# Kernel optimization log

Hardware: AMD Instinct MI355X
Metric: run time of the kernel (lower is better)

## Reference

```python
"""Hybrid bidirectional encoder trunk (Hymba-style parallel head groups).

Each layer: RMSNorm -> one combined input projection whose columns are split
between a multi-head latent attention group (low-rank q / kv compression plus a
decoupled shared rotary key, DeepSeek-V3 style) and a grouped-query attention
group (per-head RMS-normalised q/k, 2-D axial rotary over a GRID_W-wide token
grid, Flux / Qwen-Image style). Both groups attend bidirectionally over all
positions, swept in 128-query blocks. Each group output is RMS-normalised, the
two are concatenated and sent through one output projection, then added to the
residual. A squared-ReLU MLP follows (pre-RMSNorm, residual add). 16 learned
meta tokens are prepended before layer 0 and dropped after the final RMSNorm.

Inputs:  x_prompt (BATCH, SEQ, D_MODEL), x_sample (DEC_BATCH, DEC_SEQ, D_MODEL)
Outputs: (y_prompt (BATCH, SEQ, D_MODEL), y_sample (DEC_BATCH, DEC_SEQ, D_MODEL))
"""
import jax, jax.numpy as jnp
from jax import lax
import numpy as np

D_MODEL = 1024
BATCH = 2
SEQ = 16384
DEPTH = 2
DEC_BATCH = 4
DEC_SEQ = 8192

N_META = 16
GRID_W = 64
Q_BLOCK = 128
ROPE_THETA = 10000.0
NORM_EPS = 1e-6

MLA_HEADS = 8
MLA_Q_LORA = 384
MLA_KV_LORA = 256
MLA_NOPE = 64
MLA_ROPE = 32
MLA_V = 64
MLA_QK = MLA_NOPE + MLA_ROPE
MLA_OUT = MLA_HEADS * MLA_V

GQA_HEADS = 8
GQA_KV_HEADS = 2
GQA_GROUP = GQA_HEADS // GQA_KV_HEADS
GQA_HEAD_DIM = 64
GQA_AXIS_DIM = GQA_HEAD_DIM // 2
GQA_OUT = GQA_HEADS * GQA_HEAD_DIM

MIX_WIDTH = MLA_OUT + GQA_OUT
D_FF = 4 * D_MODEL

IN_SIZES = (MLA_Q_LORA, MLA_KV_LORA, MLA_ROPE,
            GQA_HEADS * GQA_HEAD_DIM, GQA_KV_HEADS * GQA_HEAD_DIM, GQA_KV_HEADS * GQA_HEAD_DIM)
IN_COLS = sum(IN_SIZES)
IN_OFFSETS = tuple(int(v) for v in np.cumsum(IN_SIZES)[:-1])


def rms_norm(x, g):
    xf = x.astype(jnp.float32)
    y = xf * lax.rsqrt(jnp.mean(xf * xf, axis=-1, keepdims=True) + NORM_EPS)
    return (y * g.astype(jnp.float32)).astype(x.dtype)


def inv_freq(dim):
    return 1.0 / (ROPE_THETA ** (jnp.arange(0, dim, 2, dtype=jnp.float32) / dim))


def cos_sin(ang):
    a = jnp.concatenate([ang, ang], axis=-1)
    return jnp.cos(a), jnp.sin(a)


def apply_rope(x, cos, sin):
    half = x.shape[-1] // 2
    x1, x2 = x[..., :half], x[..., half:]
    rot = jnp.concatenate([-x2, x1], axis=-1)
    c = cos[None, :, None, :].astype(x.dtype)
    s = sin[None, :, None, :].astype(x.dtype)
    return x * c + rot * s


def apply_axial_rope(x, row_cs, col_cs):
    xr = apply_rope(x[..., :GQA_AXIS_DIM], *row_cs)
    xc = apply_rope(x[..., GQA_AXIS_DIM:], *col_cs)
    return jnp.concatenate([xr, xc], axis=-1)


def block_attention(q, k, v, scale):
    """Bidirectional softmax attention over all keys, 128-query blocks.
    q: (B, L, Hk, G, D); k: (B, L, Hk, D); v: (B, L, Hk, Dv) -> (B, L, Hk, G, Dv).
    The N_META leading meta queries form their own leading block."""
    B, L, Hk, G, D = q.shape
    n = L - N_META
    nb = n // Q_BLOCK

    def attend(qb):
        s = jnp.einsum('bqhgd,bkhd->bhgqk', qb, k).astype(jnp.float32) * scale
        p = jax.nn.softmax(s, axis=-1).astype(v.dtype)
        return jnp.einsum('bhgqk,bkhe->bqhge', p, v)

    o_meta = attend(q[:, :N_META])
    qr = q[:, N_META:].reshape(B, nb, Q_BLOCK, Hk, G, D)
    qr = jnp.moveaxis(qr, 1, 0)
    o_real = lax.map(attend, qr)
    o_real = jnp.moveaxis(o_real, 0, 1).reshape(B, n, Hk, G, v.shape[-1])
    return jnp.concatenate([o_meta, o_real], axis=1)


def encoder_layer(x, mla_cs, row_cs, col_cs, attn_norm_g, w_in, q_a_norm_g, w_q_b,
                  kv_a_norm_g, w_kv_b, gqa_q_norm_g, gqa_k_norm_g, mla_out_norm_g,
                  gqa_out_norm_g, w_out, mlp_norm_g, w_up, w_down):
    B, L, _ = x.shape
    h = rms_norm(x, attn_norm_g)
    proj = h @ w_in
    c_q, c_kv, k_rope, gq, gk, gv = jnp.split(proj, IN_OFFSETS, axis=-1)

    q = (rms_norm(c_q, q_a_norm_g) @ w_q_b).reshape(B, L, MLA_HEADS, MLA_QK)
    q_pe = apply_rope(q[..., MLA_NOPE:], *mla_cs)
    q_mla = jnp.concatenate([q[..., :MLA_NOPE], q_pe], axis=-1)[:, :, :, None, :]
    kv = (rms_norm(c_kv, kv_a_norm_g) @ w_kv_b).reshape(B, L, MLA_HEADS, MLA_NOPE + MLA_V)
    k_nope, v_mla = kv[..., :MLA_NOPE], kv[..., MLA_NOPE:]
    k_pe = apply_rope(k_rope[:, :, None, :], *mla_cs)
    k_mla = jnp.concatenate(
        [k_nope, jnp.broadcast_to(k_pe, (B, L, MLA_HEADS, MLA_ROPE))], axis=-1)
    o_mla = block_attention(q_mla, k_mla, v_mla, MLA_QK ** -0.5).reshape(B, L, MLA_OUT)

    gq = rms_norm(gq.reshape(B, L, GQA_HEADS, GQA_HEAD_DIM), gqa_q_norm_g)
    gk = rms_norm(gk.reshape(B, L, GQA_KV_HEADS, GQA_HEAD_DIM), gqa_k_norm_g)
    gv = gv.reshape(B, L, GQA_KV_HEADS, GQA_HEAD_DIM)
    gq = apply_axial_rope(gq, row_cs, col_cs).reshape(B, L, GQA_KV_HEADS, GQA_GROUP, GQA_HEAD_DIM)
    gk = apply_axial_rope(gk, row_cs, col_cs)
    o_gqa = block_attention(gq, gk, gv, GQA_HEAD_DIM ** -0.5).reshape(B, L, GQA_OUT)

    mixed = jnp.concatenate([rms_norm(o_mla, mla_out_norm_g),
                             rms_norm(o_gqa, gqa_out_norm_g)], axis=-1) @ w_out
    x = x + mixed

    u = rms_norm(x, mlp_norm_g) @ w_up
    return x + jnp.square(jax.nn.relu(u)) @ w_down


def run_trunk(x, meta_tokens, attn_norm_g, w_in, q_a_norm_g, w_q_b, kv_a_norm_g, w_kv_b,
              gqa_q_norm_g, gqa_k_norm_g, mla_out_norm_g, gqa_out_norm_g, w_out,
              mlp_norm_g, w_up, w_down, final_norm_g):
    B, n, _ = x.shape
    L = n + N_META
    meta = jnp.broadcast_to(meta_tokens.astype(x.dtype)[None], (B, N_META, D_MODEL))
    h = jnp.concatenate([meta, x], axis=1)

    pos = jnp.arange(L, dtype=jnp.float32)
    mla_cs = cos_sin(pos[:, None] * inv_freq(MLA_ROPE)[None, :])

    rows_n = n // GRID_W
    t_rows = jnp.repeat(jnp.arange(rows_n, dtype=jnp.float32), GRID_W)
    t_cols = jnp.tile(jnp.arange(GRID_W, dtype=jnp.float32), rows_n)
    zeros = jnp.zeros((N_META,), jnp.float32)
    f_ax = inv_freq(GQA_AXIS_DIM)
    row_cs = cos_sin(jnp.concatenate([zeros, t_rows])[:, None] * f_ax[None, :])
    col_cs = cos_sin(jnp.concatenate([zeros, t_cols])[:, None] * f_ax[None, :])

    for l in range(DEPTH):
        h = encoder_layer(h, mla_cs, row_cs, col_cs, attn_norm_g[l], w_in[l], q_a_norm_g[l],
                          w_q_b[l], kv_a_norm_g[l], w_kv_b[l], gqa_q_norm_g[l],
                          gqa_k_norm_g[l], mla_out_norm_g[l], gqa_out_norm_g[l], w_out[l],
                          mlp_norm_g[l], w_up[l], w_down[l])
    h = rms_norm(h, final_norm_g)
    return h[:, N_META:]


def setup_inputs(seed: int = 0) -> dict:
    key = jax.random.key(seed)
    ks = jax.random.split(key, 20)
    f32 = jnp.float32

    def w(k, shape, fan_in):
        return jax.random.normal(k, shape, f32) * (fan_in ** -0.5)

    def gain(k, shape):
        return 1.0 + 0.1 * jax.random.normal(k, shape, f32)

    return {
        "x_prompt": jax.random.normal(ks[0], (BATCH, SEQ, D_MODEL), f32),
        "x_sample": jax.random.normal(ks[1], (DEC_BATCH, DEC_SEQ, D_MODEL), f32),
        "meta_tokens": jax.random.normal(ks[2], (N_META, D_MODEL), f32),
        "attn_norm_g": gain(ks[3], (DEPTH, D_MODEL)),
        "w_in": w(ks[4], (DEPTH, D_MODEL, IN_COLS), D_MODEL),
        "q_a_norm_g": gain(ks[5], (DEPTH, MLA_Q_LORA)),
        "w_q_b": w(ks[6], (DEPTH, MLA_Q_LORA, MLA_HEADS * MLA_QK), MLA_Q_LORA),
        "kv_a_norm_g": gain(ks[7], (DEPTH, MLA_KV_LORA)),
        "w_kv_b": w(ks[8], (DEPTH, MLA_KV_LORA, MLA_HEADS * (MLA_NOPE + MLA_V)), MLA_KV_LORA),
        "gqa_q_norm_g": gain(ks[9], (DEPTH, GQA_HEAD_DIM)),
        "gqa_k_norm_g": gain(ks[10], (DEPTH, GQA_HEAD_DIM)),
        "mla_out_norm_g": gain(ks[11], (DEPTH, MLA_OUT)),
        "gqa_out_norm_g": gain(ks[12], (DEPTH, GQA_OUT)),
        "w_out": w(ks[13], (DEPTH, MIX_WIDTH, D_MODEL), MIX_WIDTH),
        "mlp_norm_g": gain(ks[14], (DEPTH, D_MODEL)),
        "w_up": w(ks[15], (DEPTH, D_MODEL, D_FF), D_MODEL),
        "w_down": w(ks[16], (DEPTH, D_FF, D_MODEL), D_FF),
        "final_norm_g": gain(ks[17], (D_MODEL,)),
    }


def reference(x_prompt, x_sample, meta_tokens, attn_norm_g, w_in, q_a_norm_g, w_q_b,
              kv_a_norm_g, w_kv_b, gqa_q_norm_g, gqa_k_norm_g, mla_out_norm_g,
              gqa_out_norm_g, w_out, mlp_norm_g, w_up, w_down, final_norm_g):
    y_prompt = run_trunk(x_prompt, meta_tokens, attn_norm_g, w_in, q_a_norm_g, w_q_b,
                         kv_a_norm_g, w_kv_b, gqa_q_norm_g, gqa_k_norm_g, mla_out_norm_g,
                         gqa_out_norm_g, w_out, mlp_norm_g, w_up, w_down, final_norm_g)
    y_sample = run_trunk(x_sample, meta_tokens, attn_norm_g, w_in, q_a_norm_g, w_q_b,
                         kv_a_norm_g, w_kv_b, gqa_q_norm_g, gqa_k_norm_g, mla_out_norm_g,
                         gqa_out_norm_g, w_out, mlp_norm_g, w_up, w_down, final_norm_g)
    return (y_prompt, y_sample)
```

## Files before the change

### kernel.hip

```cpp
#include <hip/hip_runtime.h>
#include <hip/hip_cooperative_groups.h>
#include <stdint.h>
#include <cstdio>
namespace cg = cooperative_groups;

#ifndef PROBE_MASK
#define PROBE_MASK 0
#endif
#ifndef MK_MULTI
#define MK_MULTI 0
#endif

typedef unsigned short u16;
typedef short bf16x8 __attribute__((ext_vector_type(8)));
typedef float f32x16 __attribute__((ext_vector_type(16)));
typedef unsigned u32x4 __attribute__((ext_vector_type(4)));
typedef unsigned u32x2 __attribute__((ext_vector_type(2)));
typedef float f32x2v __attribute__((ext_vector_type(2)));
typedef __bf16 bf16x2v __attribute__((ext_vector_type(2)));
#define DI __device__ __forceinline__
#define WAVE_LDS_FENCE() asm volatile("s_waitcnt lgkmcnt(0)" ::: "memory")
#define MFMA(a, b, c) __builtin_amdgcn_mfma_f32_32x32x16_bf16((a), (b), (c), 0, 0, 0)

constexpr int MPAD = 66304;
constexpr int NTM = 518;
constexpr float EPS = 1e-6f;
constexpr float LOG2E = 1.4426950408889634f;
constexpr float QSCALE_M = 0.10206207261596575f * LOG2E;
constexpr float QSCALE_G = 0.125f * LOG2E;

constexpr size_t SZ_WIN = 1536ull * 1024, SZ_WQB = 768ull * 384, SZ_WKVB = 1024ull * 256, SZ_WOUT = 1024ull * 1024,
                 SZ_WUP = 4096ull * 1024, SZ_WDN = 1024ull * 4096;
constexpr size_t WO_IN = 0, WO_QB = WO_IN + SZ_WIN, WO_KVB = WO_QB + SZ_WQB, WO_OUT = WO_KVB + SZ_WKVB, WO_UP = WO_OUT + SZ_WOUT,
                 WO_DN = WO_UP + SZ_WUP, W_LAYER = WO_DN + SZ_WDN;
constexpr size_t OFF_W = 0;
constexpr size_t OFF_TAB = OFF_W + 2 * W_LAYER * 2;
constexpr size_t OFF_XMETA = OFF_TAB + 16400ull * 16 * 8;
constexpr size_t OFF_SSQ = OFF_XMETA + 96ull * 1024 * 4;
constexpr size_t OFF_CNT = OFF_SSQ + 4ull * MPAD * 4;
constexpr size_t OFF_HN = OFF_CNT + 1024;
constexpr size_t OFF_CQ = OFF_HN + (size_t)MPAD * 1024 * 2;
constexpr size_t OFF_CKV = OFF_CQ + (size_t)MPAD * 384 * 2;
constexpr size_t OFF_KN = OFF_CKV + (size_t)MPAD * 256 * 2;
constexpr size_t OFF_KPE = OFF_KN + (size_t)MPAD * 512 * 2;
constexpr size_t OFF_VMT = OFF_KPE + (size_t)MPAD * 32 * 2;
constexpr size_t OFF_QG = OFF_VMT + (size_t)MPAD * 512 * 2;
constexpr size_t OFF_KG = OFF_QG + (size_t)MPAD * 512 * 2;
constexpr size_t OFF_VGT = OFF_KG + (size_t)MPAD * 128 * 2;
constexpr size_t OFF_END = OFF_VGT + (size_t)MPAD * 128 * 2;
constexpr size_t OFF_U = OFF_CQ;
static_assert(OFF_U + (size_t)259 * 128 * 4096 * 2 <= OFF_END, "U fits");
static_assert(OFF_END <= 536870912ull, "workspace");

struct Params {
  const float* xp; const float* xs; const float* meta;
  const float* attn_g; const float* w_in; const float* qa_g; const float* w_qb; const float* kva_g; const float* w_kvb;
  const float* gq_g; const float* gk_g; const float* mo_g; const float* go_g; const float* w_out; const float* mlp_g;
  const float* w_up; const float* w_dn; const float* fin_g;
  float* out; char* ws;
  int phase_lo, phase_hi, probe, pad_;
};

DI unsigned pack2(float a, float b) { f32x2v f = {a, b}; bf16x2v v = __builtin_convertvector(f, bf16x2v); return __builtin_bit_cast(unsigned, v); }
DI u16 f2bf(float a) { return (u16)(pack2(a, 0.f) & 0xffffu); }
DI void store4(u16* dst, float a, float b, float c, float d) { u32x2 v = {pack2(a, b), pack2(c, d)}; *(u32x2*)dst = v; }
DI int crow(int i, int h) { return (i & 3) + 8 * (i >> 2) + 4 * h; }
DI int swap23(int r) { return (r & 0x13) | ((r & 4) << 1) | ((r & 8) >> 1); }
DI float xhalf(float v) { return __shfl_xor(v, 32); }

DI void decode_tile(int T, int& seq, int& i) {
  if (T < 258) { seq = (T >= 129) ? 1 : 0; i = T - seq * 129; }
  else { int u = T - 258; int q = u / 65; seq = 2 + q; i = u - q * 65; }
}
DI int seq_base(int seq) { return seq < 2 ? seq * 16512 : 33024 + (seq - 2) * 8320; }

DI const float* xrow_src(const Params& p, int g, bool from_input) {
  int T = g >> 7, r = g & 127, seq, i; decode_tile(T, seq, i);
  if (i == 0) {
    if (r < 112) return nullptr;
    return from_input ? p.meta + (size_t)(r - 112) * 1024 : (const float*)(p.ws + OFF_XMETA) + (size_t)(seq * 16 + r - 112) * 1024;
  }
  int j = (i - 1) * 128 + r;
  if (seq < 2) { size_t row = (size_t)seq * 16384 + j; return from_input ? p.xp + row * 1024 : p.out + row * 1024; }
  size_t row = (size_t)(seq - 2) * 8192 + j;
  return from_input ? p.xs + row * 1024 : p.out + (32768 + row) * 1024;
}
DI float* xrow_dst(const Params& p, int g) {
  int T = g >> 7, r = g & 127, seq, i; decode_tile(T, seq, i);
  if (i == 0) {
    if (r < 112) return nullptr;
    return (float*)(p.ws + OFF_XMETA) + (size_t)(seq * 16 + r - 112) * 1024;
  }
  int j = (i - 1) * 128 + r;
  if (seq < 2) { size_t row = (size_t)seq * 16384 + j; return p.out + row * 1024; }
  size_t row = (size_t)(seq - 2) * 8192 + j;
  return p.out + (32768 + row) * 1024;
}

DI int mapcol(int kind, int n) {
  if (kind == 1) { if (n < 640) return n; if (n < 1408) return n + 32; if (n < 1440) return 640 + (n - 1408); return -1; }
  if (kind == 2) { if (n < 512) return (n >> 6) * 96 + (n & 63); int m = n - 512; return (m >> 5) * 96 + 64 + (m & 31); }
  if (kind == 3) { if (n < 512) return (n >> 6) * 128 + (n & 63); int m = n - 512; return (m >> 6) * 128 + 64 + (m & 63); }
  return n;
}
DI void prep_weight(const float* __restrict__ src, int Nsrc, u16* __restrict__ dst, int Nout, int K, const float* gA, const float* gB,
                    int ksplit, int kind, int gtid, int gthreads) {
  const int total = Nout * (K >> 3);
  for (int u = gtid; u < total; u += gthreads) {
    const int n = u % Nout, kc = u / Nout;
    const int col = mapcol(kind, n);
    const int k = kc * 8;
    float v[8];
#pragma unroll
    for (int j = 0; j < 8; ++j) {
      float x = 0.f;
      if (col >= 0) {
        x = src[(size_t)(k + j) * Nsrc + col];
        if (gA) x *= (k + j < ksplit) ? gA[k + j] : gB[k + j - ksplit];
      }
      v[j] = x;
    }
    u32x4 o = {pack2(v[0], v[1]), pack2(v[2], v[3]), pack2(v[4], v[5]), pack2(v[6], v[7])};
    *(u32x4*)(dst + (size_t)n * K + k) = o;
  }
}

DI void phase_prep(const Params& p, int tid) {
  const int gtid = blockIdx.x * 256 + tid, gthreads = gridDim.x * 256;
  u16* W = (u16*)(p.ws + OFF_W);
  for (int l = 0; l < 2; ++l) {
    u16* Wl = W + (size_t)l * W_LAYER;
    prep_weight(p.w_in + (size_t)l * 1024 * 1440, 1440, Wl + WO_IN, 1536, 1024, nullptr, nullptr, 0, 1, gtid, gthreads);
    prep_weight(p.w_qb + (size_t)l * 384 * 768, 768, Wl + WO_QB, 768, 384, p.qa_g + l * 384, p.qa_g + l * 384, 384, 2, gtid, gthreads);
    prep_weight(p.w_kvb + (size_t)l * 256 * 1024, 1024, Wl + WO_KVB, 1024, 256, p.kva_g + l * 256, p.kva_g + l * 256, 256, 3, gtid, gthreads);
    prep_weight(p.w_out + (size_t)l * 1024 * 1024, 1024, Wl + WO_OUT, 1024, 1024, p.mo_g + l * 512, p.go_g + l * 512, 512, 0, gtid, gthreads);
    prep_weight(p.w_up + (size_t)l * 1024 * 4096, 4096, Wl + WO_UP, 4096, 1024, nullptr, nullptr, 0, 0, gtid, gthreads);
    prep_weight(p.w_dn + (size_t)l * 4096 * 1024, 1024, Wl + WO_DN, 1024, 4096, nullptr, nullptr, 0, 0, gtid, gthreads);
  }
  float2* tab = (float2*)(p.ws + OFF_TAB);
  for (int u = gtid; u < 16400 * 16; u += gthreads) {
    const int pos = u >> 4, f = u & 15;
    const float invf = 1.0f / powf(10000.0f, (float)(2 * f) / 32.0f);
    const float ang = (float)pos * invf;
    const double rev = (double)ang * 0.15915494309189535;
    const double fr = rev - rint(rev);
    const float x = (float)(2.0 * fr);
    tab[u] = make_float2(cospif(x), sinpif(x));
  }
  float* xm = (float*)(p.ws + OFF_XMETA);
  for (int u = gtid; u < 96 * 1024; u += gthreads) xm[u] = p.meta[u & 16383];
  int* cnt = (int*)(p.ws + OFF_CNT);
  if (gtid < 64) cnt[gtid] = 0;
}

DI void phase_norm(const Params& p, const float* __restrict__ gain, bool from_input, bool zero_ssq, int tid) {
  const int lane = tid & 63;
  const int gw = blockIdx.x * 4 + (tid >> 6), nw = gridDim.x * 4;
  u16* HN = (u16*)(p.ws + OFF_HN);
  float* ssq = (float*)(p.ws + OFF_SSQ);
  for (int g = gw; g < MPAD; g += nw) {
    const float* xr = xrow_src(p, g, from_input);
    u16* hr = HN + (size_t)g * 1024;
    if (!xr) {
      u32x4 z = {0u, 0u, 0u, 0u};
      *(u32x4*)(hr + lane * 16) = z;
      *(u32x4*)(hr + lane * 16 + 8) = z;
    } else {
      float4 v[4];
#pragma unroll
      for (int q = 0; q < 4; ++q) v[q] = ((const float4*)xr)[lane + 64 * q];
      float ss = 0.f;
#pragma unroll
      for (int q = 0; q < 4; ++q) ss += v[q].x * v[q].x + v[q].y * v[q].y + v[q].z * v[q].z + v[q].w * v[q].w;
#pragma unroll
      for (int o = 32; o >= 1; o >>= 1) ss += __shfl_xor(ss, o);
      const float rstd = rsqrtf(ss * (1.0f / 1024.0f) + EPS);
#pragma unroll
      for (int q = 0; q < 4; ++q) {
        const float4 gg = ((const float4*)gain)[lane + 64 * q];
        store4(hr + 4 * (lane + 64 * q), v[q].x * rstd * gg.x, v[q].y * rstd * gg.y, v[q].z * rstd * gg.z, v[q].w * rstd * gg.w);
      }
    }
    if (zero_ssq && lane < 4) ssq[(size_t)lane * MPAD + g] = 0.f;
  }
}

DI void phase_final(const Params& p, int tid) {
  const int lane = tid & 63;
  const int gw = blockIdx.x * 4 + (tid >> 6), nw = gridDim.x * 4;
  for (int g = gw; g < MPAD; g += nw) {
    if (((g >> 7) == 0) || ((g >> 7) == 129) || ((g >> 7) >= 258 && ((g >> 7) - 258) % 65 == 0)) continue;
    float* xr = xrow_dst(p, g);
    float4 v[4];
#pragma unroll
    for (int q = 0; q < 4; ++q) v[q] = ((const float4*)xr)[lane + 64 * q];
    float ss = 0.f;
#pragma unroll
    for (int q = 0; q < 4; ++q) ss += v[q].x * v[q].x + v[q].y * v[q].y + v[q].z * v[q].z + v[q].w * v[q].w;
#pragma unroll
    for (int o = 32; o >= 1; o >>= 1) ss += __shfl_xor(ss, o);
    const float rstd = rsqrtf(ss * (1.0f / 1024.0f) + EPS);
#pragma unroll
    for (int q = 0; q < 4; ++q) {
      const float4 gg = ((const float4*)p.fin_g)[lane + 64 * q];
      float4 o = make_float4(v[q].x * rstd * gg.x, v[q].y * rstd * gg.y, v[q].z * rstd * gg.z, v[q].w * rstd * gg.w);
      ((float4*)xr)[lane + 64 * q] = o;
    }
  }
}

constexpr int GP = 72;
struct APLin { const u16* A; int lda; DI const u16* ptr(int row, int k0) const { return A + (size_t)row * lda + k0; } };
struct APMix { const u16* QM; const u16* QG;
  DI const u16* ptr(int row, int k0) const { return k0 < 512 ? QM + (size_t)row * 768 + (k0 >> 6) * 96 : QG + (size_t)row * 512 + (k0 - 512); } };

template <bool MIDK, class AP, class EPI>
DI void gemm_tile(const AP& ap, const u16* __restrict__ W, int ldw, int K, int m0, int n0, const EPI& epi, char* smem, float r0, float r1, int tid, bool dry) {
  u16* sA = (u16*)smem;
  u16* sB = sA + 128 * GP;
  const int lane = tid & 63, wave = tid >> 6, r = lane & 31, h = lane >> 5, wm = wave >> 1, wn = wave & 1;
  const int lrow = tid >> 3, lkc = (tid & 7) * 8;
  u32x4 ra[4], rb[4];
  f32x16 acc[2][2];
#pragma unroll
  for (int a = 0; a < 2; ++a)
#pragma unroll
    for (int b = 0; b < 2; ++b)
#pragma unroll
      for (int i = 0; i < 16; ++i) acc[a][b][i] = 0.f;
  const int nk = K >> 6;
#pragma unroll
  for (int q = 0; q < 4; ++q) {
    ra[q] = *(const u32x4*)(ap.ptr(m0 + lrow + 32 * q, 0) + lkc);
    rb[q] = *(const u32x4*)(W + (size_t)(n0 + lrow + 32 * q) * ldw + lkc);
  }
  for (int kt = 0; kt < nk; ++kt) {
    __syncthreads();
#pragma unroll
    for (int q = 0; q < 4; ++q) {
      *(u32x4*)(sA + (lrow + 32 * q) * GP + lkc) = ra[q];
      *(u32x4*)(sB + (lrow + 32 * q) * GP + lkc) = rb[q];
    }
    __syncthreads();
    if (kt + 1 < nk) {
      const int k0 = (kt + 1) << 6;
#pragma unroll
      for (int q = 0; q < 4; ++q) {
        ra[q] = *(const u32x4*)(ap.ptr(m0 + lrow + 32 * q, k0) + lkc);
        rb[q] = *(const u32x4*)(W + (size_t)(n0 + lrow + 32 * q) * ldw + k0 + lkc);
      }
    }
#pragma unroll
    for (int ks = 0; ks < 4; ++ks) {
      bf16x8 wf[2], xf[2];
#pragma unroll
      for (int a = 0; a < 2; ++a) {
        wf[a] = *(const bf16x8*)(sB + (wn * 64 + a * 32 + r) * GP + ks * 16 + h * 8);
        xf[a] = *(const bf16x8*)(sA + (wm * 64 + a * 32 + r) * GP + ks * 16 + h * 8);
      }
#pragma unroll
      for (int a = 0; a < 2; ++a)
#pragma unroll
        for (int b = 0; b < 2; ++b) acc[a][b] = MFMA(wf[a], xf[b], acc[a][b]);
    }
    if (MIDK && kt == 7) {
#pragma unroll
      for (int a = 0; a < 2; ++a)
#pragma unroll
        for (int i = 0; i < 16; ++i) { acc[a][0][i] *= r0; acc[a][1][i] *= r1; }
    }
  }
  __syncthreads();
  if (!dry) epi(acc, n0 + wn * 64, m0 + wm * 64, lane, (u16*)smem + wave * 64 * GP);
}

struct ColId { DI int operator()(int ch) const { return ch * 8; } };
struct ColRope { DI int operator()(int ch) const { return (ch >> 2) * 96 + (ch & 3) * 8; } };

template <class COLF>
DI void stage_store(f32x16 (&acc)[2][2], u16* wl, int lane, u16* dst0, size_t pitch, const COLF& colf) {
  const int r = lane & 31, h = lane >> 5;
#pragma unroll
  for (int rb = 0; rb < 2; ++rb)
#pragma unroll
    for (int lb = 0; lb < 2; ++lb)
#pragma unroll
      for (int g4 = 0; g4 < 4; ++g4)
        store4(wl + (lb * 32 + r) * GP + rb * 32 + 8 * g4 + 4 * h, acc[rb][lb][4 * g4], acc[rb][lb][4 * g4 + 1], acc[rb][lb][4 * g4 + 2], acc[rb][lb][4 * g4 + 3]);
  WAVE_LDS_FENCE();
#pragma unroll
  for (int it = 0; it < 8; ++it) {
    const int row = it * 8 + (lane >> 3), ch = lane & 7;
    const u32x4 v = *(const u32x4*)(wl + row * GP + ch * 8);
    *(u32x4*)(dst0 + (size_t)row * pitch + colf(ch)) = v;
  }
  WAVE_LDS_FENCE();
}

DI void rope16(float (&v)[16], const float2* __restrict__ tabrow, int h) {
#pragma unroll
  for (int i = 0; i < 8; ++i) {
    const int f = (i & 3) + 8 * (i >> 2) + 4 * h;
    const float2 cs = tabrow[f];
    const float x1 = v[i], x2 = v[i + 8];
    v[i] = x1 * cs.x - x2 * cs.y;
    v[i + 8] = x2 * cs.x + x1 * cs.y;
  }
}

struct EpiIn {
  u16 *CQ, *CKV, *QG, *KG, *VGT, *KPE; float *ssq_q, *ssq_kv; const float *gq_g, *gk_g; const float2* tab;
  DI void operator()(f32x16 (&acc)[2][2], int nb, int mb, int lane, u16* wl) const {
    const int r = lane & 31, h = lane >> 5;
    int seq, it; decode_tile(mb >> 7, seq, it);
#pragma unroll
    for (int ti = 0; ti < 2; ++ti) {
      const int g = mb + ti * 32 + r, rr = g & 127;
      if (nb < 640) {
        float ss = 0.f;
#pragma unroll
        for (int fi = 0; fi < 2; ++fi)
#pragma unroll
          for (int i = 0; i < 16; ++i) ss += acc[fi][ti][i] * acc[fi][ti][i];
        ss += xhalf(ss);
        if (h == 0) unsafeAtomicAdd((nb < 384 ? ssq_q : ssq_kv) + g, ss);
      } else if (nb < 1280) {
        const bool isq = nb < 1152;
        const float* gg = isq ? gq_g : gk_g;
        float ss = 0.f;
#pragma unroll
        for (int fi = 0; fi < 2; ++fi)
#pragma unroll
          for (int i = 0; i < 16; ++i) ss += acc[fi][ti][i] * acc[fi][ti][i];
        ss += xhalf(ss);
        const float rstd = rsqrtf(ss * (1.0f / 64.0f) + EPS);
        const float osc = isq ? QSCALE_G : 1.0f;
        int prow = 0, pcol = 0;
        if (it > 0) { const int j = (it - 1) * 128 + rr; prow = j >> 6; pcol = j & 63; }
        u16* dst = isq ? QG + (size_t)g * 512 + (nb - 640) : KG + (size_t)g * 128 + (nb - 1152);
#pragma unroll
        for (int fi = 0; fi < 2; ++fi) {
          const int pos = fi == 0 ? prow : pcol;
          float v[16];
#pragma unroll
          for (int i = 0; i < 16; ++i) v[i] = acc[fi][ti][i] * rstd * gg[fi * 32 + crow(i, h)];
          rope16(v, tab + pos * 16, h);
#pragma unroll
          for (int g4 = 0; g4 < 4; ++g4)
            store4(dst + fi * 32 + 8 * g4 + 4 * h, v[4 * g4] * osc, v[4 * g4 + 1] * osc, v[4 * g4 + 2] * osc, v[4 * g4 + 3] * osc);
        }
      } else if (nb < 1408) {
#pragma unroll
        for (int fi = 0; fi < 2; ++fi)
#pragma unroll
          for (int i = 0; i < 16; ++i) VGT[(size_t)(nb - 1280 + fi * 32 + crow(i, h)) * MPAD + g] = f2bf(acc[fi][ti][i]);
      } else if (nb == 1408) {
        int pos = 128 * it + rr - 112; pos = pos < 0 ? 0 : pos;
        float v[16];
#pragma unroll
        for (int i = 0; i < 16; ++i) v[i] = acc[0][ti][i];
        rope16(v, tab + pos * 16, h);
#pragma unroll
        for (int g4 = 0; g4 < 4; ++g4) store4(KPE + (size_t)g * 32 + 8 * g4 + 4 * h, v[4 * g4], v[4 * g4 + 1], v[4 * g4 + 2], v[4 * g4 + 3]);
      }
    }
    if (nb < 384) stage_store(acc, wl, lane, CQ + (size_t)mb * 384 + nb, 384, ColId());
    else if (nb < 640) stage_store(acc, wl, lane, CKV + (size_t)mb * 256 + (nb - 384), 256, ColId());
  }
};

struct EpiQB {
  u16* QM; const float* ssq_q; const float2* tab;
  DI void operator()(f32x16 (&acc)[2][2], int nb, int mb, int lane, u16* wl) const {
    const int r = lane & 31, h = lane >> 5;
    int seq, it; decode_tile(mb >> 7, seq, it);
#pragma unroll
    for (int ti = 0; ti < 2; ++ti) {
      const int g = mb + ti * 32 + r, rr = g & 127;
      const float sc = rsqrtf(ssq_q[g] * (1.0f / 384.0f) + EPS) * QSCALE_M;
      if (nb < 512) {
#pragma unroll
        for (int fi = 0; fi < 2; ++fi)
#pragma unroll
          for (int i = 0; i < 16; ++i) acc[fi][ti][i] *= sc;
      } else {
        int pos = 128 * it + rr - 112; pos = pos < 0 ? 0 : pos;
#pragma unroll
        for (int fi = 0; fi < 2; ++fi) {
          float v[16];
#pragma unroll
          for (int i = 0; i < 16; ++i) v[i] = acc[fi][ti][i] * sc;
          rope16(v, tab + pos * 16, h);
#pragma unroll
          for (int i = 0; i < 16; ++i) acc[fi][ti][i] = v[i];
        }
      }
    }
    if (nb < 512) stage_store(acc, wl, lane, QM + (size_t)mb * 768 + (nb >> 6) * 96, 768, ColId());
    else stage_store(acc, wl, lane, QM + (size_t)mb * 768 + ((nb - 512) >> 5) * 96 + 64, 768, ColRope());
  }
};

struct EpiKVB {
  u16 *KN, *VMT; const float* ssq_kv;
  DI void operator()(f32x16 (&acc)[2][2], int nb, int mb, int lane, u16* wl) const {
    const int r = lane & 31, h = lane >> 5;
#pragma unroll
    for (int ti = 0; ti < 2; ++ti) {
      const int g = mb + ti * 32 + r;
      const float sc = rsqrtf(ssq_kv[g] * (1.0f / 256.0f) + EPS);
      if (nb < 512) {
#pragma unroll
        for (int fi = 0; fi < 2; ++fi)
#pragma unroll
          for (int i = 0; i < 16; ++i) acc[fi][ti][i] *= sc;
      } else {
#pragma unroll
        for (int fi = 0; fi < 2; ++fi)
#pragma unroll
          for (int i = 0; i < 16; ++i) VMT[(size_t)(nb - 512 + fi * 32 + crow(i, h)) * MPAD + g] = f2bf(acc[fi][ti][i] * sc);
      }
    }
    if (nb < 512) stage_store(acc, wl, lane, KN + (size_t)mb * 512 + nb, 512, ColId());
  }
};

DI void res_bases(const Params& p, int mt, bool from_input, const float*& sb, float*& db, int& minrow) {
  int seq, it; decode_tile(mt, seq, it);
  float* xm = (float*)(p.ws + OFF_XMETA);
  if (it == 0) {
    minrow = 112;
    db = xm + ((ptrdiff_t)seq * 16 - 112) * 1024;
    sb = from_input ? p.meta - 112 * 1024 : db;
  } else {
    minrow = 0;
    const size_t row = seq < 2 ? (size_t)seq * 16384 + (size_t)(it - 1) * 128 : 32768 + (size_t)(seq - 2) * 8192 + (size_t)(it - 1) * 128;
    db = p.out + row * 1024;
    sb = from_input ? (seq < 2 ? p.xp + row * 1024 : p.xs + (row - 32768) * 1024) : db;
  }
}

struct EpiRes {
  const float* sb; float* db; int minrow; float fin0, fin1;
  DI void operator()(f32x16 (&acc)[2][2], int nb, int mb, int lane, u16* wl) const {
    const int r = lane & 31, h = lane >> 5, mbl = mb & 127;
    float* wf = (float*)wl;
#pragma unroll
    for (int fi = 0; fi < 2; ++fi) {
#pragma unroll
      for (int ti = 0; ti < 2; ++ti) {
        const float sc = ti == 0 ? fin0 : fin1;
#pragma unroll
        for (int g4 = 0; g4 < 4; ++g4) {
          float4 o = make_float4(acc[fi][ti][4 * g4] * sc, acc[fi][ti][4 * g4 + 1] * sc, acc[fi][ti][4 * g4 + 2] * sc, acc[fi][ti][4 * g4 + 3] * sc);
          *(float4*)(wf + (ti * 32 + r) * 36 + 8 * g4 + 4 * h) = o;
        }
      }
      WAVE_LDS_FENCE();
#pragma unroll
      for (int it = 0; it < 8; ++it) {
        const int row = it * 8 + (lane >> 3), ch = lane & 7;
        const float4 a = *(const float4*)(wf + row * 36 + ch * 4);
        const int trow = mbl + row;
        if (trow >= minrow) {
          const size_t off = (size_t)trow * 1024 + nb + fi * 32 + ch * 4;
          float4 x = *(const float4*)(sb + off);
          x.x += a.x; x.y += a.y; x.z += a.z; x.w += a.w;
          *(float4*)(db + off) = x;
        }
      }
      WAVE_LDS_FENCE();
    }
  }
};

struct EpiUp {
  u16* U0;
  DI void operator()(f32x16 (&acc)[2][2], int nb, int mb, int lane, u16* wl) const {
#pragma unroll
    for (int ti = 0; ti < 2; ++ti)
#pragma unroll
      for (int fi = 0; fi < 2; ++fi)
#pragma unroll
        for (int i = 0; i < 16; ++i) { const float a = fmaxf(acc[fi][ti][i], 0.f); acc[fi][ti][i] = a * a; }
    stage_store(acc, wl, lane, U0 + (size_t)mb * 4096 + nb, 4096, ColId());
  }
};

constexpr float ATT_THR = 8.0f;

template <int DQK>
struct AttnCtx {
  static constexpr int KP = DQK + 8, NKS = DQK / 16, KCH = DQK / 8, NKL = 64 * KCH / 256, KBUF = 64 * KP, VBUF = 64 * GP;
  const u16 *Kb, *KPEb, *Vt; int kpitch, rowk0, nt, tid, r, h, sr;
  u16 *sK, *sV;
  bf16x8 qf[NKS];
  f32x16 o[2];
  float mref, l;
  u32x4 rk[NKL], rv[2];

  int koff[NKL], voff[2];
  DI void init_offs() {
#pragma unroll
    for (int q = 0; q < NKL; ++q) {
      const int c = tid + 256 * q, row = c / KCH, cc = c % KCH;
      koff[q] = (DQK == 96 && cc >= 8) ? row * 32 + (cc - 8) * 8 : row * kpitch + cc * 8;
    }
#pragma unroll
    for (int q = 0; q < 2; ++q) { const int c = tid + 256 * q, dv = c >> 3, kc = c & 7; voff[q] = dv * MPAD + kc * 8; }
  }
  DI void gload_k(int t) {
    const int row0 = rowk0 + t * 64;
    const u16* kt = Kb + (size_t)row0 * kpitch;
    const u16* pt = KPEb + (size_t)row0 * 32;
#pragma unroll
    for (int q = 0; q < NKL; ++q) {
      const int c = tid + 256 * q, cc = c % KCH;
      rk[q] = *(const u32x4*)(((DQK == 96 && cc >= 8) ? pt : kt) + koff[q]);
    }
  }
  DI void gload_v(int t) {
    const u16* vt = Vt + (rowk0 + t * 64);
#pragma unroll
    for (int q = 0; q < 2; ++q) rv[q] = *(const u32x4*)(vt + voff[q]);
  }
  DI void sstore_k(int buf) {
#pragma unroll
    for (int q = 0; q < NKL; ++q) {
      const int c = tid + 256 * q, row = c / KCH, cc = c % KCH;
      *(u32x4*)(sK + buf * KBUF + row * KP + cc * 8) = rk[q];
    }
  }
  DI void sstore_v(int buf) {
#pragma unroll
    for (int q = 0; q < 2; ++q) {
      const int c = tid + 256 * q, dv = c >> 3, kc = c & 7;
      *(u32x4*)(sV + buf * VBUF + dv * GP + kc * 8) = rv[q];
    }
  }
  DI void qk(int buf, f32x16 (&s)[2]) {
    const u16* kb = sK + buf * KBUF + sr * KP + h * 8;
#pragma unroll
    for (int kb2 = 0; kb2 < 2; ++kb2) {
#pragma unroll
      for (int i = 0; i < 16; ++i) s[kb2][i] = 0.f;
#pragma unroll
      for (int ks = 0; ks < NKS; ++ks) {
        const bf16x8 a = *(const bf16x8*)(kb + kb2 * 32 * KP + ks * 16);
        s[kb2] = MFMA(a, qf[ks], s[kb2]);
      }
    }
  }
  template <int PAR>
  DI void step(int t, f32x16 (&cur)[2], f32x16 (&nxt)[2]) {
    if (t + 1 < nt) { sstore_k(PAR ^ 1); gload_v(t + 1); }
    __syncthreads();
    if (t + 1 < nt) qk(PAR ^ 1, nxt);
    float mx = fmaxf(cur[0][0], cur[1][0]);
#pragma unroll
    for (int i = 1; i < 16; ++i) mx = fmaxf(fmaxf(cur[0][i], cur[1][i]), mx);
    if (__builtin_amdgcn_ballot_w64(mx > mref + ATT_THR) != 0ull) {
      mx = fmaxf(mx, xhalf(mx));
      const float mn = fmaxf(mref, mx);
      const float alpha = __builtin_amdgcn_exp2f(mref - mn);
      mref = mn;
      l *= alpha;
#pragma unroll
      for (int a = 0; a < 2; ++a)
#pragma unroll
        for (int i = 0; i < 16; ++i) o[a][i] *= alpha;
    }
    float psum = 0.f;
#pragma unroll
    for (int kb2 = 0; kb2 < 2; ++kb2)
#pragma unroll
      for (int i = 0; i < 16; ++i) { const float pv = __builtin_amdgcn_exp2f(cur[kb2][i] - mref); cur[kb2][i] = pv; psum += pv; }
    l += psum;
    if (t + 2 < nt) gload_k(t + 2);
    const u16* vb = sV + PAR * VBUF + r * GP + h * 8;
#pragma unroll
    for (int kb2 = 0; kb2 < 2; ++kb2)
#pragma unroll
      for (int s2 = 0; s2 < 2; ++s2) {
        u32x4 pk = {pack2(cur[kb2][8 * s2], cur[kb2][8 * s2 + 1]), pack2(cur[kb2][8 * s2 + 2], cur[kb2][8 * s2 + 3]),
                    pack2(cur[kb2][8 * s2 + 4], cur[kb2][8 * s2 + 5]), pack2(cur[kb2][8 * s2 + 6], cur[kb2][8 * s2 + 7])};
        const bf16x8 pf = __builtin_bit_cast(bf16x8, pk);
#pragma unroll
        for (int db = 0; db < 2; ++db) {
          const bf16x8 a = *(const bf16x8*)(vb + db * 32 * GP + kb2 * 32 + s2 * 16);
          o[db] = MFMA(a, pf, o[db]);
        }
      }
    if (t + 1 < nt) sstore_v(PAR ^ 1);
  }
};

template <int DQK>
DI void attn_item(const u16* __restrict__ Qb, int qpitch, const u16* __restrict__ Kb, int kpitch, const u16* __restrict__ KPEb,
                  const u16* __restrict__ Vt, float* __restrict__ ssq, int rowq0, int rowk0, int nt, char* smem, int tid, bool dry) {
  typedef AttnCtx<DQK> C;
  C c;
  const int lane = tid & 63, wave = tid >> 6, r = lane & 31, h = lane >> 5;
  c.Kb = Kb; c.KPEb = KPEb; c.Vt = Vt; c.kpitch = kpitch; c.rowk0 = rowk0; c.nt = nt; c.tid = tid; c.r = r; c.h = h; c.sr = swap23(r);
  c.sK = (u16*)smem; c.sV = c.sK + 2 * C::KBUF;
  c.init_offs();
  const int myrow = rowq0 + wave * 32 + r;
  {
    const u16* qrow = Qb + (size_t)myrow * qpitch + h * 8;
#pragma unroll
    for (int ks = 0; ks < C::NKS; ++ks) c.qf[ks] = *(const bf16x8*)(qrow + ks * 16);
  }
#pragma unroll
  for (int a = 0; a < 2; ++a)
#pragma unroll
    for (int i = 0; i < 16; ++i) c.o[a][i] = 0.f;
  c.mref = -1e30f; c.l = 0.f;
  f32x16 sa[2], sb[2];
  c.gload_k(0); c.gload_v(0);
  __syncthreads();
  c.sstore_k(0); c.sstore_v(0);
  if (nt > 1) c.gload_k(1);
  __syncthreads();
  c.qk(0, sa);
#pragma unroll
  for (int i = 0; i < 16; ++i) {
    sa[0][i] = -1e30f;
    if (swap23(crow(i, h)) < 16) sa[1][i] = -1e30f;
  }
  int t = 0;
  for (; t + 1 < nt; t += 2) {
    c.template step<0>(t, sa, sb);
    c.template step<1>(t + 1, sb, sa);
  }
  if (t < nt) c.template step<0>(t, sa, sb);
  if (dry) return;
  float l = c.l;
  l += xhalf(l);
  const float inv = 1.0f / l;
  float ss = 0.f;
  u16* orow = (u16*)Qb + (size_t)myrow * qpitch;
#pragma unroll
  for (int db = 0; db < 2; ++db)
#pragma unroll
    for (int g4 = 0; g4 < 4; ++g4) {
      const float a0 = c.o[db][4 * g4] * inv, a1 = c.o[db][4 * g4 + 1] * inv, a2 = c.o[db][4 * g4 + 2] * inv, a3 = c.o[db][4 * g4 + 3] * inv;
      ss += a0 * a0 + a1 * a1 + a2 * a2 + a3 * a3;
      store4(orow + db * 32 + 8 * g4 + 4 * h, a0, a1, a2, a3);
    }
  ss += xhalf(ss);
  if (h == 0) unsafeAtomicAdd(ssq + myrow, ss);
}

constexpr int N_ITEMS = 8288;
DI void phase_attn(const Params& p, int layer, char* smem, int* s_item, int tid, bool dry) {
  int* cnt = (int*)(p.ws + OFF_CNT) + layer + (dry ? 2 : 0);
  u16* QM = (u16*)(p.ws + OFF_HN);
  const u16* KN = (const u16*)(p.ws + OFF_KN);
  const u16* KPE = (const u16*)(p.ws + OFF_KPE);
  const u16* VMT = (const u16*)(p.ws + OFF_VMT);
  u16* QG = (u16*)(p.ws + OFF_QG);
  const u16* KG = (const u16*)(p.ws + OFF_KG);
  const u16* VGT = (const u16*)(p.ws + OFF_VGT);
  float* ssq = (float*)(p.ws + OFF_SSQ);
  for (;;) {
    if (tid == 0) *s_item = atomicAdd(cnt, 1);
    __syncthreads();
    const int it = *s_item;
    __syncthreads();
    if (it >= N_ITEMS) break;
    int grp, seq, head, qi, nt;
    if (it < 4128) { grp = it / 2064; const int u = it - grp * 2064; const int sh = u / 129; qi = u - sh * 129; seq = sh >> 3; head = sh & 7; nt = 257; }
    else { const int u0 = it - 4128; grp = u0 / 2080; const int u = u0 - grp * 2080; const int sh = u / 65; qi = u - sh * 65; seq = 2 + (sh >> 3); head = sh & 7; nt = 129; }
    const int P = seq_base(seq);
    if (grp == 0)
      attn_item<96>(QM + head * 96, 768, KN + head * 64, 512, KPE, VMT + (size_t)head * 64 * MPAD, ssq + 2 * (size_t)MPAD, P + qi * 128, P + 64, nt, smem, tid, dry);
    else
      attn_item<64>(QG + head * 64, 512, KG + (head >> 2) * 64, 128, nullptr, VGT + (size_t)(head >> 2) * 64 * MPAD, ssq + 3 * (size_t)MPAD, P + qi * 128, P + 64, nt, smem, tid, dry);
  }
}

__global__ void __launch_bounds__(256, 2) mega(Params pin) {
  __shared__ __attribute__((aligned(16))) char smem[2 * 64 * 104 * 2 + 2 * 64 * GP * 2];
  __shared__ int s_item;
  const int G = gridDim.x, b = blockIdx.x;
  const int vb = ((G & 7) == 0) ? ((b & 7) * (G >> 3) + (b >> 3)) : b;
  for (int st = pin.phase_lo; st < pin.phase_hi; ++st) {
    int ph; bool dry = false;
    if (st == 0) ph = 0;
    else if (st == 41) ph = 21;
    else {
      const int u = st - 1, lay = u / 20, v = u - lay * 20, sb = v >> 1;
      dry = (v & 1) == 0;
      if (dry && !((pin.probe >> sb) & 1)) continue;
      ph = 1 + lay * 10 + sb;
    }
    if (st > pin.phase_lo) cg::this_grid().sync();
    Params p = pin;
    asm volatile("" : "+s"(p.xp), "+s"(p.xs), "+s"(p.meta), "+s"(p.attn_g), "+s"(p.w_in), "+s"(p.qa_g), "+s"(p.w_qb), "+s"(p.kva_g), "+s"(p.w_kvb), "+s"(p.gq_g));
    asm volatile("" : "+s"(p.gk_g), "+s"(p.mo_g), "+s"(p.go_g), "+s"(p.w_out), "+s"(p.mlp_g), "+s"(p.w_up), "+s"(p.w_dn), "+s"(p.fin_g), "+s"(p.out), "+s"(p.ws));
    int tid = threadIdx.x;
    asm volatile("" : "+v"(tid));
    const int lane = tid & 63, wave = tid >> 6, r = lane & 31;
    float* ssq = (float*)(p.ws + OFF_SSQ);
    const float2* tab = (const float2*)(p.ws + OFF_TAB);
    if (ph == 0) { phase_prep(p, tid); continue; }
    if (ph == 21) { phase_final(p, tid); continue; }
    const int layer = (ph - 1) / 10, sub = (ph - 1) % 10;
    const u16* Wl = (const u16*)(p.ws + OFF_W) + (size_t)layer * W_LAYER;
    if (sub == 0) {
      phase_norm(p, p.attn_g + layer * 1024, layer == 0, true, tid);
    } else if (sub == 1) {
      EpiIn e; e.CQ = (u16*)(p.ws + OFF_CQ); e.CKV = (u16*)(p.ws + OFF_CKV); e.QG = (u16*)(p.ws + OFF_QG); e.KG = (u16*)(p.ws + OFF_KG);
      e.VGT = (u16*)(p.ws + OFF_VGT); e.KPE = (u16*)(p.ws + OFF_KPE); e.ssq_q = ssq; e.ssq_kv = ssq + MPAD;
      e.gq_g = p.gq_g + layer * 64; e.gk_g = p.gk_g + layer * 64; e.tab = tab;
      APLin ap{(const u16*)(p.ws + OFF_HN), 1024};
      for (int t = vb; t < NTM * 12; t += G) { const int mt = t / 12, nt = t - mt * 12; gemm_tile<false>(ap, Wl + WO_IN, 1024, 1024, mt * 128, nt * 128, e, smem, 1.f, 1.f, tid, dry); }
    } else if (sub == 2) {
      EpiQB e2; e2.QM = (u16*)(p.ws + OFF_HN); e2.ssq_q = ssq; e2.tab = tab;
      EpiKVB e3; e3.KN = (u16*)(p.ws + OFF_KN); e3.VMT = (u16*)(p.ws + OFF_VMT); e3.ssq_kv = ssq + MPAD;
      APLin a2{(const u16*)(p.ws + OFF_CQ), 384};
      APLin a3{(const u16*)(p.ws + OFF_CKV), 256};
      for (int t = vb; t < NTM * 14; t += G) {
        if (t < NTM * 6) { const int mt = t / 6, nt = t - mt * 6; gemm_tile<false>(a2, Wl + WO_QB, 384, 384, mt * 128, nt * 128, e2, smem, 1.f, 1.f, tid, dry); }
        else { const int u = t - NTM * 6; const int mt = u >> 3, nt = u & 7; gemm_tile<false>(a3, Wl + WO_KVB, 256, 256, mt * 128, nt * 128, e3, smem, 1.f, 1.f, tid, dry); }
      }
    } else if (sub == 3) {
      phase_attn(p, layer, smem, &s_item, tid, dry);
    } else if (sub == 4) {
      APMix ap{(const u16*)(p.ws + OFF_HN), (const u16*)(p.ws + OFF_QG)};
      for (int t = vb; t < NTM * 8; t += G) {
        const int mt = t >> 3, nt = t & 7;
        const int g0 = mt * 128 + (wave >> 1) * 64 + r;
        const float ra0 = rsqrtf(ssq[2 * (size_t)MPAD + g0] * (1.0f / 512.0f) + EPS), rg0 = rsqrtf(ssq[3 * (size_t)MPAD + g0] * (1.0f / 512.0f) + EPS);
        const float ra1 = rsqrtf(ssq[2 * (size_t)MPAD + g0 + 32] * (1.0f / 512.0f) + EPS), rg1 = rsqrtf(ssq[3 * (size_t)MPAD + g0 + 32] * (1.0f / 512.0f) + EPS);
        EpiRes e; res_bases(p, mt, layer == 0, e.sb, e.db, e.minrow); e.fin0 = rg0; e.fin1 = rg1;
        gemm_tile<true>(ap, Wl + WO_OUT, 1024, 1024, mt * 128, nt * 128, e, smem, ra0 / rg0, ra1 / rg1, tid, dry);
      }
    } else if (sub == 5) {
      phase_norm(p, p.mlp_g + layer * 1024, false, false, tid);
    } else if (sub == 6 || sub == 8) {
      const int mh = (sub - 6) >> 1;
      EpiUp e; e.U0 = (u16*)(p.ws + OFF_U) - (size_t)mh * 259 * 128 * 4096;
      APLin ap{(const u16*)(p.ws + OFF_HN), 1024};
      for (int t = vb; t < 259 * 32; t += G) { const int mt = mh * 259 + (t >> 5), nt = t & 31; gemm_tile<false>(ap, Wl + WO_UP, 1024, 1024, mt * 128, nt * 128, e, smem, 1.f, 1.f, tid, dry); }
    } else {
      const int mh = (sub - 7) >> 1;
      APLin ap{(const u16*)(p.ws + OFF_U) - (size_t)mh * 259 * 128 * 4096, 4096};
      for (int t = vb; t < 259 * 8; t += G) {
        const int mt = mh * 259 + (t >> 3), nt = t & 7;
        EpiRes e; res_bases(p, mt, false, e.sb, e.db, e.minrow); e.fin0 = 1.f; e.fin1 = 1.f;
        gemm_tile<false>(ap, Wl + WO_DN, 4096, 4096, mt * 128, nt * 128, e, smem, 1.f, 1.f, tid, dry);
      }
    }
  }
}

extern "C" void kernel_launch(void* const* d_in, const int* in_sizes, int n_in, void* d_out, int out_size, void* d_ws, size_t ws_size,
                              hipStream_t stream) {
  static int grid_blocks = 0;
  if (!grid_blocks) {
    int dev = 0, cus = 0, per_cu = 0;
    hipGetDevice(&dev);
    hipDeviceGetAttribute(&cus, hipDeviceAttributeMultiprocessorCount, dev);
    hipOccupancyMaxActiveBlocksPerMultiprocessor(&per_cu, mega, 256, 0);
    if (per_cu > 2) per_cu = 2;
    if (per_cu < 1) per_cu = 1;
    grid_blocks = cus * per_cu;
  }
  Params p{};
  p.xp = (const float*)d_in[0]; p.xs = (const float*)d_in[1]; p.meta = (const float*)d_in[2];
  p.attn_g = (const float*)d_in[3]; p.w_in = (const float*)d_in[4]; p.qa_g = (const float*)d_in[5]; p.w_qb = (const float*)d_in[6];
  p.kva_g = (const float*)d_in[7]; p.w_kvb = (const float*)d_in[8]; p.gq_g = (const float*)d_in[9]; p.gk_g = (const float*)d_in[10];
  p.mo_g = (const float*)d_in[11]; p.go_g = (const float*)d_in[12]; p.w_out = (const float*)d_in[13]; p.mlp_g = (const float*)d_in[14];
  p.w_up = (const float*)d_in[15]; p.w_dn = (const float*)d_in[16]; p.fin_g = (const float*)d_in[17];
  p.out = (float*)d_out; p.ws = (char*)d_ws;
#if MK_MULTI
  for (int ph = 0; ph < 42; ++ph) {
    p.phase_lo = ph; p.phase_hi = ph + 1; p.probe = PROBE_MASK;
    if (ph > 0 && ph < 41 && ((ph - 1) & 1) == 0 && !((PROBE_MASK >> (((ph - 1) % 20) >> 1)) & 1)) continue;
    hipLaunchKernelGGL(mega, dim3(grid_blocks), dim3(256), 0, stream, p);
  }
#else
  p.phase_lo = 0; p.phase_hi = 42; p.probe = PROBE_MASK;
  void* args[] = {&p};
  hipError_t e = hipLaunchCooperativeKernel((void*)mega, dim3(grid_blocks), dim3(256), args, 0, stream);
  if (e != hipSuccess) fprintf(stderr, "cooperative launch failed: %s (grid %d)\n", hipGetErrorString(e), grid_blocks);
#endif
}
```

Before: 16.50 ms.

## Double-buffer GEMM LDS tiles, fold softmax max into MFMA, swizzle up-proj tiles

The GEMM tile loop now keeps two LDS stages, so the next K-slice is stored while the current one is consumed, which drops one barrier per iteration and doubles shared memory use. The attention QK step adds an extra MFMA with a ones/negated-max operand, so scores come out already shifted by the running max. The max is rounded to bf16 so that operand is exact, and this removes the per-element subtraction before exp. The MLP up-projection tile order is also remapped into 8x8 blocks to improve L2 reuse. The larger LDS footprint may lower occupancy under the 2-blocks-per-CU launch bound.

```diff
diff --git a/kernel.hip b/kernel.hip
--- a/kernel.hip
+++ b/kernel.hip
@@ -216,6 +216,7 @@
 
 template <bool MIDK, class AP, class EPI>
 DI void gemm_tile(const AP& ap, const u16* __restrict__ W, int ldw, int K, int m0, int n0, const EPI& epi, char* smem, float r0, float r1, int tid, bool dry) {
+  constexpr int SBUF = 2 * 128 * GP;
   u16* sA = (u16*)smem;
   u16* sB = sA + 128 * GP;
   const int lane = tid & 63, wave = tid >> 6, r = lane & 31, h = lane >> 5, wm = wave >> 1, wn = wave & 1;
@@ -234,20 +235,35 @@
     ra[q] = *(const u32x4*)(ap.ptr(m0 + lrow + 32 * q, 0) + lkc);
     rb[q] = *(const u32x4*)(W + (size_t)(n0 + lrow + 32 * q) * ldw + lkc);
   }
+  __syncthreads();
+#pragma unroll
+  for (int q = 0; q < 4; ++q) {
+    *(u32x4*)(sA + (lrow + 32 * q) * GP + lkc) = ra[q];
+    *(u32x4*)(sB + (lrow + 32 * q) * GP + lkc) = rb[q];
+  }
+  if (nk > 1) {
+#pragma unroll
+    for (int q = 0; q < 4; ++q) {
+      ra[q] = *(const u32x4*)(ap.ptr(m0 + lrow + 32 * q, 64) + lkc);
+      rb[q] = *(const u32x4*)(W + (size_t)(n0 + lrow + 32 * q) * ldw + 64 + lkc);
+    }
+  }
+  __syncthreads();
   for (int kt = 0; kt < nk; ++kt) {
-    __syncthreads();
-#pragma unroll
-    for (int q = 0; q < 4; ++q) {
-      *(u32x4*)(sA + (lrow + 32 * q) * GP + lkc) = ra[q];
-      *(u32x4*)(sB + (lrow + 32 * q) * GP + lkc) = rb[q];
-    }
-    __syncthreads();
+    const int cb = (kt & 1) * SBUF, nb_ = SBUF - cb;
     if (kt + 1 < nk) {
-      const int k0 = (kt + 1) << 6;
 #pragma unroll
       for (int q = 0; q < 4; ++q) {
-        ra[q] = *(const u32x4*)(ap.ptr(m0 + lrow + 32 * q, k0) + lkc);
-        rb[q] = *(const u32x4*)(W + (size_t)(n0 + lrow + 32 * q) * ldw + k0 + lkc);
+        *(u32x4*)(sA + nb_ + (lrow + 32 * q) * GP + lkc) = ra[q];
+        *(u32x4*)(sB + nb_ + (lrow + 32 * q) * GP + lkc) = rb[q];
+      }
+      if (kt + 2 < nk) {
+        const int k0 = (kt + 2) << 6;
+#pragma unroll
+        for (int q = 0; q < 4; ++q) {
+          ra[q] = *(const u32x4*)(ap.ptr(m0 + lrow + 32 * q, k0) + lkc);
+          rb[q] = *(const u32x4*)(W + (size_t)(n0 + lrow + 32 * q) * ldw + k0 + lkc);
+        }
       }
     }
 #pragma unroll
@@ -255,8 +271,8 @@
       bf16x8 wf[2], xf[2];
 #pragma unroll
       for (int a = 0; a < 2; ++a) {
-        wf[a] = *(const bf16x8*)(sB + (wn * 64 + a * 32 + r) * GP + ks * 16 + h * 8);
-        xf[a] = *(const bf16x8*)(sA + (wm * 64 + a * 32 + r) * GP + ks * 16 + h * 8);
+        wf[a] = *(const bf16x8*)(sB + cb + (wn * 64 + a * 32 + r) * GP + ks * 16 + h * 8);
+        xf[a] = *(const bf16x8*)(sA + cb + (wm * 64 + a * 32 + r) * GP + ks * 16 + h * 8);
       }
 #pragma unroll
       for (int a = 0; a < 2; ++a)
@@ -269,8 +285,8 @@
 #pragma unroll
         for (int i = 0; i < 16; ++i) { acc[a][0][i] *= r0; acc[a][1][i] *= r1; }
     }
-  }
-  __syncthreads();
+    __syncthreads();
+  }
   if (!dry) epi(acc, n0 + wn * 64, m0 + wm * 64, lane, (u16*)smem + wave * 64 * GP);
 }
 
@@ -494,7 +510,7 @@
   static constexpr int KP = DQK + 8, NKS = DQK / 16, KCH = DQK / 8, NKL = 64 * KCH / 256, KBUF = 64 * KP, VBUF = 64 * GP;
   const u16 *Kb, *KPEb, *Vt; int kpitch, rowk0, nt, tid, r, h, sr;
   u16 *sK, *sV;
-  bf16x8 qf[NKS];
+  bf16x8 qf[NKS], kone, qm;
   f32x16 o[2];
   float mref, l;
   u32x4 rk[NKL], rv[2];
@@ -541,15 +557,18 @@
   DI void qk(int buf, f32x16 (&s)[2]) {
     const u16* kb = sK + buf * KBUF + sr * KP + h * 8;
 #pragma unroll
-    for (int kb2 = 0; kb2 < 2; ++kb2) {
+    for (int kb2 = 0; kb2 < 2; ++kb2)
 #pragma unroll
       for (int i = 0; i < 16; ++i) s[kb2][i] = 0.f;
 #pragma unroll
-      for (int ks = 0; ks < NKS; ++ks) {
+    for (int ks = 0; ks < NKS; ++ks)
+#pragma unroll
+      for (int kb2 = 0; kb2 < 2; ++kb2) {
         const bf16x8 a = *(const bf16x8*)(kb + kb2 * 32 * KP + ks * 16);
         s[kb2] = MFMA(a, qf[ks], s[kb2]);
       }
-    }
+    s[0] = MFMA(kone, qm, s[0]);
+    s[1] = MFMA(kone, qm, s[1]);
   }
   template <int PAR>
   DI void step(int t, f32x16 (&cur)[2], f32x16 (&nxt)[2]) {
@@ -559,22 +578,27 @@
     float mx = fmaxf(cur[0][0], cur[1][0]);
 #pragma unroll
     for (int i = 1; i < 16; ++i) mx = fmaxf(fmaxf(cur[0][i], cur[1][i]), mx);
-    if (__builtin_amdgcn_ballot_w64(mx > mref + ATT_THR) != 0ull) {
+    if (__builtin_amdgcn_ballot_w64(mx > ATT_THR) != 0ull) {
+      asm volatile("" ::: "memory");
       mx = fmaxf(mx, xhalf(mx));
-      const float mn = fmaxf(mref, mx);
-      const float alpha = __builtin_amdgcn_exp2f(mref - mn);
+      const float want = mref + fmaxf(mx, 0.f);
+      const float mn = __uint_as_float(pack2(want, 0.f) << 16);
+      const float d = mn - mref;
+      const float alpha = __builtin_amdgcn_exp2f(-d);
       mref = mn;
       l *= alpha;
 #pragma unroll
       for (int a = 0; a < 2; ++a)
 #pragma unroll
-        for (int i = 0; i < 16; ++i) o[a][i] *= alpha;
+        for (int i = 0; i < 16; ++i) { o[a][i] *= alpha; cur[a][i] -= d; nxt[a][i] -= d; }
+      u32x4 q4 = {h == 0 ? (pack2(-mn, 0.f) & 0xffffu) : 0u, 0u, 0u, 0u};
+      qm = __builtin_bit_cast(bf16x8, q4);
     }
     float psum = 0.f;
 #pragma unroll
     for (int kb2 = 0; kb2 < 2; ++kb2)
 #pragma unroll
-      for (int i = 0; i < 16; ++i) { const float pv = __builtin_amdgcn_exp2f(cur[kb2][i] - mref); cur[kb2][i] = pv; psum += pv; }
+      for (int i = 0; i < 16; ++i) { const float pv = __builtin_amdgcn_exp2f(cur[kb2][i]); cur[kb2][i] = pv; psum += pv; }
     l += psum;
     if (t + 2 < nt) gload_k(t + 2);
     const u16* vb = sV + PAR * VBUF + r * GP + h * 8;
@@ -614,7 +638,11 @@
   for (int a = 0; a < 2; ++a)
 #pragma unroll
     for (int i = 0; i < 16; ++i) c.o[a][i] = 0.f;
-  c.mref = -1e30f; c.l = 0.f;
+  c.mref = 0.f; c.l = 0.f;
+  {
+    u32x4 k1 = {h == 0 ? 0x3F80u : 0u, 0u, 0u, 0u}, z4 = {0u, 0u, 0u, 0u};
+    c.kone = __builtin_bit_cast(bf16x8, k1); c.qm = __builtin_bit_cast(bf16x8, z4);
+  }
   f32x16 sa[2], sb[2];
   c.gload_k(0); c.gload_v(0);
   __syncthreads();
@@ -680,7 +708,7 @@
 }
 
 __global__ void __launch_bounds__(256, 2) mega(Params pin) {
-  __shared__ __attribute__((aligned(16))) char smem[2 * 64 * 104 * 2 + 2 * 64 * GP * 2];
+  __shared__ __attribute__((aligned(16))) char smem[2 * 2 * 128 * GP * 2];
   __shared__ int s_item;
   const int G = gridDim.x, b = blockIdx.x;
   const int vb = ((G & 7) == 0) ? ((b & 7) * (G >> 3) + (b >> 3)) : b;
@@ -742,7 +770,12 @@
       const int mh = (sub - 6) >> 1;
       EpiUp e; e.U0 = (u16*)(p.ws + OFF_U) - (size_t)mh * 259 * 128 * 4096;
       APLin ap{(const u16*)(p.ws + OFF_HN), 1024};
-      for (int t = vb; t < 259 * 32; t += G) { const int mt = mh * 259 + (t >> 5), nt = t & 31; gemm_tile<false>(ap, Wl + WO_UP, 1024, 1024, mt * 128, nt * 128, e, smem, 1.f, 1.f, tid, dry); }
+      for (int t = vb; t < 259 * 32; t += G) {
+        int ml, nt;
+        if (t < 256 * 32) { const int blk = t >> 6, w = t & 63; ml = (blk >> 2) * 8 + (w >> 3); nt = (blk & 3) * 8 + (w & 7); }
+        else { ml = t >> 5; nt = t & 31; }
+        gemm_tile<false>(ap, Wl + WO_UP, 1024, 1024, (mh * 259 + ml) * 128, nt * 128, e, smem, 1.f, 1.f, tid, dry);
+      }
     } else {
       const int mh = (sub - 7) >> 1;
       APLin ap{(const u16*)(p.ws + OFF_U) - (size_t)mh * 259 * 128 * 4096, 4096};
```

Result: no change. 16.21 ms (-1.8%).
